# Performance work log

Measured on AMD Instinct MI355X. Metric: run time of the kernel, lower is better.

The kernel has to match this reference:

```python
import jax
import jax.numpy as jnp
from jax import lax

D_MODEL = 1024
BATCH = 8
SEQ = 2048
DEPTH = 2

N_MEM = 256
EXPAND = 2
D_INNER = EXPAND * D_MODEL
D_XATTN = D_INNER // 4
XATTN_HEADS = 4
XATTN_HEAD_DIM = D_XATTN // XATTN_HEADS
D_MIX = D_INNER - D_XATTN

MLSTM_HEADS = 4
MLSTM_HEAD_DIM = D_MIX // MLSTM_HEADS
MLSTM_CONV = 4
QKV_BLOCK = 4
N_QKV_BLOCKS = D_MIX // QKV_BLOCK
MLSTM_CHUNK = 64
ML_IN_W = D_MIX + D_XATTN + D_INNER

RWKV_HEAD_DIM = 64
RWKV_HEADS = D_MIX // RWKV_HEAD_DIM
DECAY_RANK = 64
ICLR_RANK = 64
VRES_RANK = 32
GATE_RANK = 128
RW_SHIFT_W = 3 * D_MIX + DECAY_RANK + ICLR_RANK + VRES_RANK + GATE_RANK
RW_IN_W = RW_SHIFT_W + D_XATTN + D_INNER

N_MLSTM = (DEPTH + 1) // 2
N_RWKV = DEPTH // 2

RMS_EPS = 1e-6
MHLN_EPS = 1e-5
RWKV_GN_EPS = 64e-5
L2_EPS = 1e-12


def rms_norm(x, g):
    xf = x.astype(jnp.float32)
    y = xf * lax.rsqrt(jnp.mean(xf * xf, axis=-1, keepdims=True) + RMS_EPS)
    return (y * g.astype(jnp.float32)).astype(x.dtype)


def head_norm(x, n_heads, eps):
    xf = x.astype(jnp.float32).reshape(x.shape[:-1] + (n_heads, -1))
    mu = jnp.mean(xf, axis=-1, keepdims=True)
    var = jnp.mean(jnp.square(xf - mu), axis=-1, keepdims=True)
    return ((xf - mu) * lax.rsqrt(var + eps)).reshape(x.shape)


def causal_dwconv(x, w, b):
    k_w, c = w.shape
    y = lax.conv_general_dilated(x, w[:, None, :].astype(x.dtype), window_strides=(1,),
                                 padding=[(k_w - 1, 0)], dimension_numbers=('NWC', 'WIO', 'NWC'),
                                 feature_group_count=c)
    return y + b.astype(x.dtype)


def blockdiag_linear(x, w):
    xb = x.reshape(x.shape[:-1] + w.shape[:2])
    return jnp.einsum('bsni,nio->bsno', xb, w.astype(x.dtype)).reshape(x.shape)


def token_shift_mix(p, mu):
    prev = jnp.pad(p, ((0, 0), (1, 0), (0, 0)))[:, :-1]
    return p + (prev - p) * mu.astype(p.dtype)


def mlstm_chunkwise(q, k, v, i_pre, logf):
    bsz, nh, seq, dh = q.shape
    n_chunks = seq // MLSTM_CHUNK

    def chunks(t):
        t = t.reshape(t.shape[:2] + (n_chunks, MLSTM_CHUNK) + t.shape[3:])
        return jnp.moveaxis(t, 2, 0)

    causal = jnp.tril(jnp.ones((MLSTM_CHUNK, MLSTM_CHUNK), dtype=bool))

    def step(carry, inp):
        c_st, n_st, m_st = carry
        qb, kb, vb, ib, fb = inp
        b = jnp.cumsum(fb, axis=-1)
        d_mat = jnp.where(causal, b[..., :, None] - b[..., None, :] + ib[..., None, :], -jnp.inf)
        inter = b + m_st[..., None]
        m_t = jnp.maximum(jnp.max(d_mat, axis=-1), inter)
        s = jnp.einsum('bhtd,bhsd->bhts', qb, kb) * jnp.exp(d_mat - m_t[..., None])
        g_in = jnp.exp(inter - m_t)
        num = jnp.einsum('bhts,bhse->bhte', s, vb) + g_in[..., None] * jnp.einsum('bhtd,bhde->bhte', qb, c_st)
        den = jnp.sum(s, axis=-1) + g_in * jnp.einsum('bhtd,bhd->bht', qb, n_st)
        h = num / jnp.maximum(jnp.abs(den), jnp.exp(-m_t))[..., None]
        b_last = b[..., -1]
        w_s = b_last[..., None] - b + ib
        m_new = jnp.maximum(b_last + m_st, jnp.max(w_s, axis=-1))
        kw = kb * jnp.exp(w_s - m_new[..., None])[..., None]
        g_old = jnp.exp(b_last + m_st - m_new)
        c_new = g_old[..., None, None] * c_st + jnp.einsum('bhsd,bhse->bhde', kw, vb)
        n_new = g_old[..., None] * n_st + jnp.sum(kw, axis=2)
        return (c_new, n_new, m_new), h

    init = (jnp.zeros((bsz, nh, dh, dh), jnp.float32), jnp.zeros((bsz, nh, dh), jnp.float32),
            jnp.zeros((bsz, nh), jnp.float32))
    _, hs = lax.scan(step, init, (chunks(q), chunks(k), chunks(v), chunks(i_pre), chunks(logf)))
    return jnp.moveaxis(hs, 0, 2).reshape(bsz, nh, seq, dh)


def mlstm_mixer(u, conv_w, conv_b, wq, wk, wv, w_gate, b_gate, mhn_g, skip):
    bsz, seq, _ = u.shape
    xc = jax.nn.silu(causal_dwconv(u, conv_w, conv_b))
    q = blockdiag_linear(xc, wq)
    k = blockdiag_linear(xc, wk)
    v = blockdiag_linear(u, wv)
    gates = (jnp.concatenate([q, k, v], axis=-1) @ w_gate.astype(u.dtype)).astype(jnp.float32) + b_gate
    i_pre = jnp.moveaxis(gates[..., :MLSTM_HEADS], -1, 1)
    logf = jax.nn.log_sigmoid(jnp.moveaxis(gates[..., MLSTM_HEADS:], -1, 1))

    def heads(t):
        return t.astype(jnp.float32).reshape(bsz, seq, MLSTM_HEADS, MLSTM_HEAD_DIM).transpose(0, 2, 1, 3)

    h = mlstm_chunkwise(heads(q), heads(k) * (MLSTM_HEAD_DIM ** -0.5), heads(v), i_pre, logf)
    h = h.transpose(0, 2, 1, 3).reshape(bsz, seq, D_MIX)
    h = head_norm(h, MLSTM_HEADS, MHLN_EPS) * mhn_g + skip * xc.astype(jnp.float32)
    return h, v


def wkv7_scan(r, w, k, v, a, b):
    bsz, _, nh, n = r.shape

    def step(state, inp):
        r_t, w_t, k_t, v_t, a_t, b_t = inp
        sa = jnp.einsum('bhij,bhj->bhi', state, a_t)
        state = (state * w_t[..., None, :] + sa[..., :, None] * b_t[..., None, :]
                 + v_t[..., :, None] * k_t[..., None, :])
        return state, jnp.einsum('bhij,bhj->bhi', state, r_t)

    s0 = jnp.zeros((bsz, nh, n, n), jnp.float32)
    xs = tuple(jnp.moveaxis(t, 1, 0) for t in (r, w, k, v, a, b))
    _, out = lax.scan(step, s0, xs)
    return jnp.moveaxis(out, 0, 1)


def rwkv7_mixer(p, v_first, w_lora2, w0, a_lora2, a0, v_lora2, v0, g_lora2, k_k, k_a, r_k, lnx_g, lnx_b):
    p = p.astype(jnp.float32)
    bsz, seq, _ = p.shape
    cuts = [D_MIX, 2 * D_MIX, 3 * D_MIX, 3 * D_MIX + DECAY_RANK, 3 * D_MIX + DECAY_RANK + ICLR_RANK,
            3 * D_MIX + DECAY_RANK + ICLR_RANK + VRES_RANK]
    r, k, v, wl, al, vl, gl = jnp.split(p, cuts, axis=-1)
    logw = -jax.nn.softplus(-(w0 + jnp.tanh(wl) @ w_lora2)) - 0.5
    decay = jnp.exp(-jnp.exp(logw))
    a = jax.nn.sigmoid(a0 + al @ a_lora2)
    v = v + (v_first.astype(jnp.float32) - v) * jax.nn.sigmoid(v0 + vl @ v_lora2)
    g = jax.nn.sigmoid(gl) @ g_lora2

    def heads(t):
        return t.reshape(bsz, seq, RWKV_HEADS, RWKV_HEAD_DIM)

    kk = heads(k * k_k)
    kk = kk / jnp.maximum(jnp.sqrt(jnp.sum(kk * kk, axis=-1, keepdims=True)), L2_EPS)
    k = k * (1.0 + (a - 1.0) * k_a)
    rh, kh, vh, ah = heads(r), heads(k), heads(v), heads(a)
    out = wkv7_scan(rh, heads(decay), kh, vh, -kk, kk * ah)
    out = head_norm(out.reshape(bsz, seq, D_MIX), RWKV_HEADS, RWKV_GN_EPS) * lnx_g + lnx_b
    bonus = jnp.sum(rh * kh * r_k, axis=-1, keepdims=True) * vh
    return (out + bonus.reshape(bsz, seq, D_MIX)) * g


def memory_attention(qm, mem_n, w_kv):
    bsz, seq, _ = qm.shape
    km, vm = jnp.split(mem_n @ w_kv.astype(mem_n.dtype), 2, axis=-1)
    q = qm.reshape(bsz, seq, XATTN_HEADS, XATTN_HEAD_DIM)
    km = km.reshape(bsz, -1, XATTN_HEADS, XATTN_HEAD_DIM)
    vm = vm.reshape(bsz, -1, XATTN_HEADS, XATTN_HEAD_DIM)
    s = jnp.einsum('bshd,bmhd->bhsm', q, km).astype(jnp.float32) * (XATTN_HEAD_DIM ** -0.5)
    pr = jax.nn.softmax(s, axis=-1)
    o = jnp.einsum('bhsm,bmhd->bshd', pr, vm.astype(jnp.float32))
    return o.reshape(bsz, seq, D_XATTN)


def setup_inputs(seed: int = 0) -> dict:
    key = jax.random.key(seed)
    ks = iter(jax.random.split(key, 48))
    f32 = jnp.float32

    def nrm(shape, scale):
        return jax.random.normal(next(ks), shape, f32) * scale

    def gain(shape):
        return 1.0 + nrm(shape, 0.02)

    x = nrm((BATCH, SEQ, D_MODEL), 1.0)
    mem = nrm((BATCH, N_MEM, D_MODEL), 1.0)
    norm_g = gain((DEPTH, D_MODEL))
    mem_norm_g = gain((DEPTH, D_MODEL))
    mem_kv_w = nrm((DEPTH, D_MODEL, 2 * D_XATTN), D_MODEL ** -0.5)
    w_out = nrm((DEPTH, D_INNER, D_MODEL), D_INNER ** -0.5)
    ml_w_in = nrm((N_MLSTM, D_MODEL, ML_IN_W), D_MODEL ** -0.5)
    ml_conv_w = nrm((N_MLSTM, MLSTM_CONV, D_MIX), MLSTM_CONV ** -0.5)
    ml_conv_b = nrm((N_MLSTM, D_MIX), 0.01)
    ml_wq = nrm((N_MLSTM, N_QKV_BLOCKS, QKV_BLOCK, QKV_BLOCK), QKV_BLOCK ** -0.5)
    ml_wk = nrm((N_MLSTM, N_QKV_BLOCKS, QKV_BLOCK, QKV_BLOCK), QKV_BLOCK ** -0.5)
    ml_wv = nrm((N_MLSTM, N_QKV_BLOCKS, QKV_BLOCK, QKV_BLOCK), QKV_BLOCK ** -0.5)
    ml_w_gate = nrm((N_MLSTM, 3 * D_MIX, 2 * MLSTM_HEADS), (3 * D_MIX) ** -0.5)
    fgate_bias = jnp.linspace(3.0, 6.0, MLSTM_HEADS, dtype=f32)
    ml_b_gate = jnp.concatenate([nrm((N_MLSTM, MLSTM_HEADS), 0.1),
                                 fgate_bias[None] + nrm((N_MLSTM, MLSTM_HEADS), 0.1)], axis=-1)
    ml_mhn_g = gain((N_MLSTM, D_MIX))
    ml_skip = gain((N_MLSTM, D_MIX))
    rw_w_in = nrm((N_RWKV, D_MODEL, RW_IN_W), D_MODEL ** -0.5)
    rw_mu = jax.random.uniform(next(ks), (N_RWKV, RW_SHIFT_W), f32, 0.0, 1.0)
    rw_w_lora2 = nrm((N_RWKV, DECAY_RANK, D_MIX), 0.5 * DECAY_RANK ** -0.5)
    chan = jnp.linspace(0.0, 1.0, D_MIX, dtype=f32)
    rw_w0 = (-6.5 + 5.0 * chan ** 0.85)[None] + nrm((N_RWKV, D_MIX), 0.1)
    rw_a_lora2 = nrm((N_RWKV, ICLR_RANK, D_MIX), 0.5 * ICLR_RANK ** -0.5)
    rw_a0 = nrm((N_RWKV, D_MIX), 0.1)
    rw_v_lora2 = nrm((N_RWKV, VRES_RANK, D_MIX), 0.5 * VRES_RANK ** -0.5)
    rw_v0 = 1.0 + nrm((N_RWKV, D_MIX), 0.1)
    rw_g_lora2 = nrm((N_RWKV, GATE_RANK, D_MIX), GATE_RANK ** -0.5)
    rw_k_k = 0.85 + nrm((N_RWKV, D_MIX), 0.02)
    rw_k_a = 1.0 + nrm((N_RWKV, D_MIX), 0.02)
    rw_r_k = -0.04 + nrm((N_RWKV, RWKV_HEADS, RWKV_HEAD_DIM), 0.02)
    rw_lnx_g = gain((N_RWKV, D_MIX))
    rw_lnx_b = nrm((N_RWKV, D_MIX), 0.01)
    final_g = gain((D_MODEL,))
    return {'x': x, 'mem': mem, 'norm_g': norm_g, 'mem_norm_g': mem_norm_g, 'mem_kv_w': mem_kv_w,
            'w_out': w_out, 'ml_w_in': ml_w_in, 'ml_conv_w': ml_conv_w, 'ml_conv_b': ml_conv_b,
            'ml_wq': ml_wq, 'ml_wk': ml_wk, 'ml_wv': ml_wv, 'ml_w_gate': ml_w_gate, 'ml_b_gate': ml_b_gate,
            'ml_mhn_g': ml_mhn_g, 'ml_skip': ml_skip, 'rw_w_in': rw_w_in, 'rw_mu': rw_mu,
            'rw_w_lora2': rw_w_lora2, 'rw_w0': rw_w0, 'rw_a_lora2': rw_a_lora2, 'rw_a0': rw_a0,
            'rw_v_lora2': rw_v_lora2, 'rw_v0': rw_v0, 'rw_g_lora2': rw_g_lora2, 'rw_k_k': rw_k_k,
            'rw_k_a': rw_k_a, 'rw_r_k': rw_r_k, 'rw_lnx_g': rw_lnx_g, 'rw_lnx_b': rw_lnx_b,
            'final_g': final_g}


# ... rest of the reference not shown
```

## Files before the change

kernel.hip:

```cpp
#include <hip/hip_runtime.h>
#include <cstdio>
#include <cstdint>

#define LAS __attribute__((address_space(3)))
typedef unsigned short bf16_t;
typedef short bf16x8 __attribute__((ext_vector_type(8)));
typedef short bf16x4 __attribute__((ext_vector_type(4)));
typedef float f32x4 __attribute__((ext_vector_type(4)));
typedef float f32x2 __attribute__((ext_vector_type(2)));
typedef unsigned u32x4 __attribute__((ext_vector_type(4)));
typedef unsigned u32x2 __attribute__((ext_vector_type(2)));

constexpr int NB = 8, SEQ = 2048, DM = 1024, NSEG = 4, SEGT = 512, MS = NB * SEGT;
constexpr int DMIX = 1536, DX = 512, DIN = 2048;
constexpr int ML_W = 4096, RW_SHIFT = 4896, RW_W = 7456;
constexpr int P1W = 5120, P2W = 2560;
constexpr size_t MiB = 1u << 20;
constexpr size_t OFF_WT0 = 0, OFF_WT1 = 8 * MiB, OFF_WO0T = 23 * MiB, OFF_WO1T = 27 * MiB, OFF_WKVT = 31 * MiB  ,
                 OFF_KMEM = 35 * MiB  , OFF_LORAT = 43 * MiB, OFF_MISC = 45 * MiB,
                 OFF_CST = 46 * MiB, OFF_NST = 65 * MiB, OFF_RST = 65 * MiB + 512 * 1024, OFF_H = 69 * MiB, OFF_VF = 77 * MiB,
                 OFF_SEG = 89 * MiB, OFF_MEMN = 248 * MiB;
constexpr size_t OFF_BAR = OFF_MISC, OFF_UTAIL = OFF_MISC + 64 * 1024, OFF_PTAIL = OFF_MISC + 256 * 1024;
constexpr size_t S0_P0 = 0, S0_Q = 32 * MiB, S0_K = 44 * MiB, S0_KT = 56 * MiB, S0_VT = 68 * MiB, S0_XC = 80 * MiB, S0_HRAW = 92 * MiB,
                 S0_YMEM = 116 * MiB, S0_Y = 120 * MiB, S0_GATE = 136 * MiB;
// ... 429 lines not shown
    for (int it = c.bid; it < MS / 8; it += c.G) {
        const int row0 = it * 8, b = row0 >> 9, tl0 = row0 & 511;
        __syncthreads();
        if (n < 384) {
            float um[3][4];
#pragma unroll
            for (int j = 1; j <= 3; ++j) { u32x2 raw = (u32x2){0u, 0u};
                if (tl0 - j >= 0) raw = *(const u32x2*)(P0 + (unsigned)((row0 - j) * ML_W + n * 4));
                else if (seg > 0) raw = *(const u32x2*)(UT + (unsigned)((b * 3 + (3 - j)) * DMIX + n * 4));
                um[3 - j][0] = bflo(raw.x); um[3 - j][1] = bfhi(raw.x); um[3 - j][2] = bflo(raw.y); um[3 - j][3] = bfhi(raw.y); }
            u32x2 nraw = *(const u32x2*)(P0 + (unsigned)(row0 * ML_W + n * 4));
#pragma unroll 1
            for (int tt = 0; tt < 8; ++tt) {
                const unsigned row = (unsigned)(row0 + tt);
                const u32x2 raw = nraw;
                if (tt + 1 < 8) nraw = *(const u32x2*)(P0 + (unsigned)((row + 1) * ML_W + n * 4));
                float u[4] = {bflo(raw.x), bfhi(raw.x), bflo(raw.y), bfhi(raw.y)}, xc[4], q[4], k[4], v[4];
                { int nn = n; asm volatile("" : "+v"(nn));
                  const f32x4 cb = *(const f32x4*)(p.ml_conv_b + nn * 4), c0 = *(const f32x4*)(p.ml_conv_w + nn * 4), c1 = *(const f32x4*)(p.ml_conv_w + DMIX + nn * 4),
                              c2 = *(const f32x4*)(p.ml_conv_w + 2 * DMIX + nn * 4), c3 = *(const f32x4*)(p.ml_conv_w + 3 * DMIX + nn * 4);
#pragma unroll
                  for (int i = 0; i < 4; ++i) { const float y = cb[i] + c0[i] * um[0][i] + c1[i] * um[1][i] + c2[i] * um[2][i] + c3[i] * u[i]; xc[i] = siluf_(y); } }
                const float ks = 0.05103103630798288f;
#pragma unroll
                for (int o = 0; o < 4; ++o) { q[o] = xc[0] * wq[0][o] + xc[1] * wq[1][o] + xc[2] * wq[2][o] + xc[3] * wq[3][o];
                    k[o] = (xc[0] * wk[0][o] + xc[1] * wk[1][o] + xc[2] * wk[2][o] + xc[3] * wk[3][o]) * ks;
                    v[o] = u[0] * wv[0][o] + u[1] * wv[1][o] + u[2] * wv[2][o] + u[3] * wv[3][o]; }
#pragma unroll
                for (int g = 0; g < 8; ++g) red[(tt * 8 + g) * 384 + n] = xc[0] * G12[0][g] + xc[1] * G12[1][g] + xc[2] * G12[2][g] + xc[3] * G12[3][g] + u[0] * G3[0][g] + u[1] * G3[1][g] + u[2] * G3[2][g] + u[3] * G3[3][g];
                u32x2 w; w.x = pk2(q[0], q[1]); w.y = pk2(q[2], q[3]); *(u32x2*)(Qb + (unsigned)(row * DMIX + n * 4)) = w;
                w.x = pk2(k[0], k[1]); w.y = pk2(k[2], k[3]); *(u32x2*)(Kb + (unsigned)(row * DMIX + n * 4)) = w;
                w.x = pk2(xc[0], xc[1]); w.y = pk2(xc[2], xc[3]); *(u32x2*)(XC + (unsigned)(row * DMIX + n * 4)) = w;
                w.x = pk2(v[0], v[1]); w.y = pk2(v[2], v[3]); *(u32x2*)(VF + (unsigned)(row * DMIX + n * 4)) = w;
#pragma unroll
                for (int o = 0; o < 4; ++o) { kst[(o * 384 + n) * 8 + tt] = f2bf(k[o]); vst[(o * 384 + n) * 8 + tt] = f2bf(v[o]); }
#pragma unroll
                for (int i = 0; i < 4; ++i) { um[0][i] = um[1][i]; um[1][i] = um[2][i]; um[2][i] = u[i]; }
            }
            const int hd = n / 96, dch = (n % 96) * 4;
#pragma unroll
            for (int o = 0; o < 4; ++o) { const unsigned off = (unsigned)(((b * 4 + hd) * 384 + dch + o) * SEGT + tl0);
                *(u32x4*)(KT + off) = *(const LAS u32x4*)(kst + (o * 384 + n) * 8); *(u32x4*)(VT + off) = *(const LAS u32x4*)(vst + (o * 384 + n) * 8); }
        }
        __syncthreads();
        { const int v = c.tid >> 3, part = c.tid & 7; float s = 0.f;
#pragma unroll 8
          for (int i = 0; i < 48; ++i) s += red[v * 384 + part * 48 + i];
          s += __shfl_xor(s, 1); s += __shfl_xor(s, 2); s += __shfl_xor(s, 4);
          if (part == 0) { const int tt = v >> 3, g = v & 7; const float gate = s + p.ml_b_gate[g];
              if (g < 4) IPRE[(b * 4 + g) * SEGT + tl0 + tt] = gate; else LOGF[(b * 4 + g - 4) * SEGT + tl0 + tt] = -softplusf_(-gate); } }
    }
}

__device__ __forceinline__ void attn_item(const P& p, const Ctx& c, int layer, int it, const bf16_t* Qp, int ldq, bf16_t* YM) {
    const int b = it >> 3, head = (it >> 1) & 3, qb = it & 1;
    const bf16_t* Kg = (const bf16_t*)(p.ws + OFF_KMEM + (size_t)layer * 4 * MiB) + (size_t)(b * 256) * 512 + head * 128;
    const bf16_t* Vg = (const bf16_t*)(p.ws + OFF_KMEM + (size_t)layer * 4 * MiB + 2 * MiB) + (size_t)(head * 128) * 2048 + b * 256;
    LAS bf16_t* Ks = (LAS bf16_t*)c.lds;
    LAS bf16_t* Vs = Ks + 256 * 136;
    const int l15 = c.lane & 15, quad = c.lane >> 4;
    __syncthreads();
#pragma unroll
    for (int r = 0; r < 8; ++r) { const int id = c.tid + 512 * r; { const int i = id >> 4, c8 = (id & 15) * 8; *(LAS u32x4*)(Ks + i * 136 + c8) = *(const u32x4*)(Kg + (size_t)i * 512 + c8); }
        { const int i = id >> 5, c8 = (id & 31) * 8; *(LAS u32x4*)(Vs + i * 264 + c8) = *(const u32x4*)(Vg + (size_t)i * 2048 + c8); } }
    __syncthreads();
#pragma unroll 1
    for (int pass = 0; pass < 2; ++pass) {
        const int row0 = b * SEGT + qb * 256 + c.wv * 32 + pass * 16;
        bf16x8 qf[4];
#pragma unroll
        for (int kk = 0; kk < 4; ++kk) qf[kk] = *(const bf16x8*)(Qp + (size_t)(row0 + l15) * ldq + head * 128 + kk * 32 + quad * 8);
        f32x4 acc[16];
#pragma unroll
        for (int mt = 0; mt < 16; ++mt) { acc[mt] = (f32x4){0.f, 0.f, 0.f, 0.f};
#pragma unroll
            for (int kk = 0; kk < 4; ++kk) { const bf16x8 a = *(const LAS bf16x8*)(Ks + (mt * 16 + l15) * 136 + kk * 32 + quad * 8); acc[mt] = mfma16(a, qf[kk], acc[mt]); }
            if ((mt & 3) == 3) __builtin_amdgcn_sched_barrier(0); }
        float mx = -1e30f;
#pragma unroll
        for (int mt = 0; mt < 16; ++mt)
#pragma unroll
            for (int j = 0; j < 4; ++j) mx = fmaxf(mx, acc[mt][j]);
        mx = fmaxf(mx, __shfl_xor(mx, 16)); mx = fmaxf(mx, __shfl_xor(mx, 32));
        const float sc = 0.08838834764831845f * 1.4426950408889634f; float sm = 0.f;
#pragma unroll
        for (int mt = 0; mt < 16; ++mt)
#pragma unroll
            for (int j = 0; j < 4; ++j) { const float e = exp2f((acc[mt][j] - mx) * sc); acc[mt][j] = e; sm += e; }
        sm += __shfl_xor(sm, 16); sm += __shfl_xor(sm, 32);
        const float inv = frcp(sm);
        bf16x8 pa[8];
#pragma unroll
        for (int kp = 0; kp < 8; ++kp) {
            u32x4 aw; aw.x = pk2(acc[2 * kp][0] * inv, acc[2 * kp][1] * inv); aw.y = pk2(acc[2 * kp][2] * inv, acc[2 * kp][3] * inv);
            aw.z = pk2(acc[2 * kp + 1][0] * inv, acc[2 * kp + 1][1] * inv); aw.w = pk2(acc[2 * kp + 1][2] * inv, acc[2 * kp + 1][3] * inv);
            __builtin_memcpy(&pa[kp], &aw, 16); }
        __builtin_amdgcn_sched_barrier(0);
        f32x4 o[8];
#pragma unroll
        for (int nt = 0; nt < 8; ++nt) o[nt] = (f32x4){0.f, 0.f, 0.f, 0.f};
#pragma unroll
        for (int kp = 0; kp < 8; ++kp) {
            const bf16x8 a = pa[kp];
#pragma unroll
            for (int nt = 0; nt < 8; ++nt) { const LAS bf16_t* vp = Vs + (nt * 16 + l15) * 264 + 2 * kp * 16 + quad * 4;
                const u32x2 lo = *(const LAS u32x2*)vp, hi = *(const LAS u32x2*)(vp + 16); u32x4 bw = (u32x4){lo.x, lo.y, hi.x, hi.y}; bf16x8 bfr; __builtin_memcpy(&bfr, &bw, 16);
                o[nt] = mfma16(a, bfr, o[nt]); }
            __builtin_amdgcn_sched_barrier(0);
        }
#pragma unroll
        for (int nt = 0; nt < 8; ++nt)
#pragma unroll
            for (int j = 0; j < 4; ++j) YM[(size_t)(row0 + quad * 4 + j) * DX + head * 128 + nt * 16 + l15] = f2bf(o[nt][j]);
    }
}

__device__ __forceinline__ void mlstm_item(const P& p, const Ctx& c, int seg, int w, bool save) {
    const int b = w / 24, h = (w / 6) & 3, sl = w % 6;
    const bf16_t* Qb = (const bf16_t*)(c.seg + S0_Q); const bf16_t* Kb = (const bf16_t*)(c.seg + S0_K); const bf16_t* KT = (const bf16_t*)(c.seg + S0_KT); const bf16_t* VT = (const bf16_t*)(c.seg + S0_VT);
    const float* IPRE = (const float*)(c.seg + S0_GATE); const float* LOGF = IPRE + 32 * SEGT;
    bf16_t* HR = (bf16_t*)(c.seg + S0_HRAW);
    float* CST = (float*)(p.ws + OFF_CST) + (size_t)w * 64 * 384; float* NST = (float*)(p.ws + OFF_NST) + (size_t)w * 384;
    LAS bf16_t* Cimg = (LAS bf16_t*)c.lds;
    LAS bf16_t* Qs = Cimg + 64 * 392;
    LAS bf16_t* Ks = Qs + 64 * 136;
    LAS bf16_t* KTs = Ks + 64 * 136;
    LAS bf16_t* VTs = KTs + 128 * 72;
    LAS bf16_t* VWs = VTs + 64 * 72;
    LAS bf16_t* Sp = VWs + 64 * 72;
    LAS float* fl = (LAS float*)(Sp + 64 * 72);
    LAS float* bcum = fl; LAS float* ipr = fl + 64; LAS float* wgt = fl + 128; LAS float* gin = fl + 192; LAS float* qn = fl + 256; LAS float* rden = fl + 320;
    LAS float* gtotp = fl + 384; LAS float* nold = fl + 400; LAS float* nnew = fl + 800;
    const int l15c = c.lane & 15, quadc = c.lane >> 4, e16 = c.wv & 3, par = c.wv >> 2;
    f32x4 C[12];
    __syncthreads();
    if (seg > 0) {
#pragma unroll
        for (int j = 0; j < 12; ++j)
#pragma unroll
            for (int jj = 0; jj < 4; ++jj) C[j][jj] = CST[(size_t)(e16 * 16 + quadc * 4 + jj) * 384 + (2 * j + par) * 16 + l15c];
        if (c.tid < 384) nold[c.tid] = NST[c.tid];
    } else {
#pragma unroll
        for (int j = 0; j < 12; ++j) C[j] = (f32x4){0.f, 0.f, 0.f, 0.f};
        if (c.tid < 384) nold[c.tid] = 0.f;
    }
    u32x4 pq[2], pk[2], pt[2], pvt; float plf = 0.f, pip = 0.f;
    auto gl_piece = [&](int ch, int pp, int tidv) {
#pragma unroll
        for (int r = 0; r < 2; ++r) { const int id = tidv + 512 * r;
            { const int i = id >> 4, c8 = (id & 15) * 8; const size_t go = ((size_t)b * SEGT + ch * 64 + i) * DMIX + h * 384 + pp * 128 + c8; pq[r] = *(const u32x4*)(Qb + go); pk[r] = *(const u32x4*)(Kb + go); }
            { const int dd = id >> 3, c8 = (id & 7) * 8; pt[r] = *(const u32x4*)(KT + ((size_t)(b * 4 + h) * 384 + pp * 128 + dd) * SEGT + ch * 64 + c8); } } };
    auto gl_chunk = [&](int ch, int tidv) { const int i = tidv >> 3, c8 = (tidv & 7) * 8;
        pvt = *(const u32x4*)(VT + ((size_t)(b * 4 + h) * 384 + sl * 64 + i) * SEGT + ch * 64 + c8);
        if (c.wv == 0) { plf = LOGF[(b * 4 + h) * SEGT + ch * 64 + c.lane]; pip = IPRE[(b * 4 + h) * SEGT + ch * 64 + c.lane]; } };
    { int t0 = c.tid; asm volatile("" : "+v"(t0)); gl_chunk(0, t0); gl_piece(0, 0, t0); }
#pragma unroll 1
    for (int ch = 0; ch < 8; ++ch) {
        const int tl0 = ch * 64; const size_t row0 = (size_t)b * SEGT + tl0;
        int tidv = c.tid, l15 = l15c, quad = quadc;
        asm volatile("" : "+v"(tidv), "+v"(l15), "+v"(quad));
        lds_barrier();
        if (c.wv == 0) {
            float bc = plf;
#pragma unroll
            for (int o = 1; o < 64; o <<= 1) { const float t = __shfl_up(bc, o); if (c.lane >= o) bc += t; }
// ... 261 lines not shown
    f32x2 S0a, S0b, S1a, S1b;
    if (seg > 0) { const f32x4 s0 = *(const f32x4*)(RST + (2 * rp) * 64 + cq * 4), s1 = *(const f32x4*)(RST + (2 * rp + 1) * 64 + cq * 4);
        S0a = (f32x2){s0[0], s0[1]}; S0b = (f32x2){s0[2], s0[3]}; S1a = (f32x2){s1[0], s1[1]}; S1b = (f32x2){s1[2], s1[3]}; }
    else { S0a = S0b = S1a = S1b = (f32x2){0.f, 0.f}; }
    const int e4 = c.tid * 4, stt = e4 >> 6, scc = e4 & 63;
    f32x4 gw; u32x2 ga, gb, gk, gq, gv; f32x4 gbr;
    auto gload = [&](int blk) { const size_t go = ((size_t)b * SEGT + blk * TB + stt) * DMIX + hh * 64 + scc;
        gw = *(const f32x4*)(SW + go); ga = *(const u32x2*)(SA + go); gb = *(const u32x2*)(SB + go); gk = *(const u32x2*)(SK + go); gq = *(const u32x2*)(SQ + go); gv = *(const u32x2*)(SV + go);
        if (c.tid < TB) gbr = *(const f32x4*)(BRKR + (((size_t)b * SEGT + blk * TB + c.tid) * 24 + hh) * 4); };
    auto lstore = [&](int buf) { LAS float* r = L0 + buf * (TB * REC) + stt * REC + scc;
        *(LAS f32x4*)(r) = gw; *(LAS f32x4*)(r + 64) = (f32x4){bflo(ga.x), bfhi(ga.x), bflo(ga.y), bfhi(ga.y)}; *(LAS f32x4*)(r + 128) = (f32x4){bflo(gb.x), bfhi(gb.x), bflo(gb.y), bfhi(gb.y)};
        *(LAS f32x4*)(r + 192) = (f32x4){bflo(gk.x), bfhi(gk.x), bflo(gk.y), bfhi(gk.y)}; *(LAS f32x4*)(r + 256) = (f32x4){bflo(gq.x), bfhi(gq.x), bflo(gq.y), bfhi(gq.y)};
        *(LAS f32x4*)(r + 320) = (f32x4){bflo(gv.x), bfhi(gv.x), bflo(gv.y), bfhi(gv.y)};
        if (c.tid < TB) { LAS float* q = L0 + buf * (TB * REC) + c.tid * REC + 384; *(LAS f32x2*)q = (f32x2){gbr[0], gbr[1]}; } };
    __syncthreads();
    gload(0); lstore(0);
    __syncthreads();
#pragma unroll 1
    for (int blk = 0; blk < SEGT / TB; ++blk) {
        const int buf = blk & 1;
        if (blk + 1 < SEGT / TB) gload(blk + 1);
        const LAS float* base = L0 + buf * (TB * REC);
        const size_t rowb = (size_t)b * SEGT + blk * TB;
        f32x4 nw4 = *(const LAS f32x4*)(base + cq * 4), na4 = *(const LAS f32x4*)(base + 64 + cq * 4), nb4 = *(const LAS f32x4*)(base + 128 + cq * 4), nk4 = *(const LAS f32x4*)(base + 192 + cq * 4), nq4 = *(const LAS f32x4*)(base + 256 + cq * 4);
        f32x2 nv2 = *(const LAS f32x2*)(base + 320 + 2 * rp), nbk = *(const LAS f32x2*)(base + 384);
#pragma unroll 2
        for (int tt = 0; tt < TB; ++tt) {
            const f32x4 w4 = nw4, a4 = na4, b4 = nb4, k4 = nk4, q4 = nq4; const f32x2 v2 = nv2, bk = nbk;
            { const LAS float* r = base + (tt + 1 < TB ? tt + 1 : tt) * REC;
              nw4 = *(const LAS f32x4*)(r + cq * 4); na4 = *(const LAS f32x4*)(r + 64 + cq * 4); nb4 = *(const LAS f32x4*)(r + 128 + cq * 4); nk4 = *(const LAS f32x4*)(r + 192 + cq * 4); nq4 = *(const LAS f32x4*)(r + 256 + cq * 4);
              nv2 = *(const LAS f32x2*)(r + 320 + 2 * rp); nbk = *(const LAS f32x2*)(r + 384); }
            const f32x2 wa = (f32x2){w4[0], w4[1]}, wb = (f32x2){w4[2], w4[3]}, aa = (f32x2){a4[0], a4[1]}, ab = (f32x2){a4[2], a4[3]}, ba = (f32x2){b4[0], b4[1]}, bb = (f32x2){b4[2], b4[3]};
            const f32x2 ka = (f32x2){k4[0], k4[1]}, kb = (f32x2){k4[2], k4[3]}, qa = (f32x2){q4[0], q4[1]}, qb = (f32x2){q4[2], q4[3]};
            f32x2 t0 = S0a * aa + S0b * ab, t1 = S0a * qa + S0b * qb, t2 = S1a * aa + S1b * ab, t3 = S1a * qa + S1b * qb;
            float pa0 = t0.x + t0.y, pt0 = t1.x + t1.y, pa1 = t2.x + t2.y, pt1 = t3.x + t3.y;
            row16_allsum4(pa0, pa1, pt0, pt1);
            const f32x2 pa0v = (f32x2){pa0, pa0}, pa1v = (f32x2){pa1, pa1}, v0v = (f32x2){v2.x, v2.x}, v1v = (f32x2){v2.y, v2.y};
            S0a = S0a * wa + pa0v * ba + v0v * ka; S0b = S0b * wb + pa0v * bb + v0v * kb;
            S1a = S1a * wa + pa1v * ba + v1v * ka; S1b = S1b * wb + pa1v * bb + v1v * kb;
            if (cq == 0) { const f32x2 y = (f32x2){pt0 + pa0 * bk.x + v2.x * bk.y, pt1 + pa1 * bk.x + v2.y * bk.y};
                *(f32x2*)(O + (rowb + tt) * DMIX + hh * 64 + 2 * rp) = y; }
        }
        if (blk + 1 < SEGT / TB) lstore(buf ^ 1);
        __syncthreads();
    }
    if (!save) return;
    *(f32x4*)(RST + (2 * rp) * 64 + cq * 4) = (f32x4){S0a.x, S0a.y, S0b.x, S0b.y}; *(f32x4*)(RST + (2 * rp + 1) * 64 + cq * 4) = (f32x4){S1a.x, S1a.y, S1b.x, S1b.y};
}

__device__ __forceinline__ void rwkv_chunk_item(const P& p, const Ctx& c, int seg, int w, bool save) {
    const int b = w / 24, hh = w % 24;
    const bf16_t* SA = (const bf16_t*)(c.seg + S1_A); const bf16_t* SB = (const bf16_t*)(c.seg + S1_B); const bf16_t* SK = (const bf16_t*)(c.seg + S1_K);
    const bf16_t* SR = (const bf16_t*)(c.seg + S1_Q); const bf16_t* SV = (const bf16_t*)(c.seg + S1_V); const float* GTB = (const float*)(c.seg + S1_W);
    bf16_t* O = (bf16_t*)(c.seg + S1_O); float* RST = (float*)(p.ws + OFF_RST) + (size_t)w * 4096;
    constexpr int O_EA = 0  , O_EB = 4608  , O_EBT = 9216  , O_UV = 14336  ,
                  O_MT1 = 19456  , O_NT = 20736  , O_MABT = 22016  ,
                  O_GT = 23296  , OPB = 23552;
    LAS unsigned char* OB = c.lds;
    LAS bf16_t* S0I = (LAS bf16_t*)(c.lds + 2 * OPB);
    LAS float* XF = (LAS float*)(c.lds + 2 * OPB + 9216);
    const int l15c = c.lane & 15, quadc = c.lane >> 4;
    f32x4 S[2];
#pragma unroll
    for (int x = 0; x < 2; ++x) { const int ti = c.wv * 2 + x, mt = ti >> 2, nt = ti & 3;
#pragma unroll
        for (int jj = 0; jj < 4; ++jj) S[x][jj] = (seg > 0) ? RST[(mt * 16 + quadc * 4 + jj) * 64 + nt * 16 + l15c] : 0.f; }
    unsigned ga = 0, gb = 0, gk = 0, gr = 0, gv = 0; float gg = 1.f;
    auto gload = [&](int ch, int tidv) { const int t = tidv >> 5, j0 = (tidv & 31) * 2; const size_t go = ((size_t)b * SEGT + ch * 16 + t) * DMIX + hh * 64 + j0;
        ga = *(const unsigned*)(SA + go); gb = *(const unsigned*)(SB + go); gk = *(const unsigned*)(SK + go); gr = *(const unsigned*)(SR + go); gv = *(const unsigned*)(SV + go);
        if (tidv < 64) gg = GTB[((size_t)(b * 32 + ch) * 24 + hh) * 64 + tidv]; };
    auto lstore = [&](int pb, int tidv) { const int t = tidv >> 5, j0 = (tidv & 31) * 2;
        LAS bf16_t* EA = (LAS bf16_t*)(OB + pb * OPB + O_EA); LAS bf16_t* EB = (LAS bf16_t*)(OB + pb * OPB + O_EB); LAS bf16_t* EBT = (LAS bf16_t*)(OB + pb * OPB + O_EBT);
        LAS bf16_t* UV = (LAS bf16_t*)(OB + pb * OPB + O_UV); LAS float* GT = (LAS float*)(OB + pb * OPB + O_GT);
        *(LAS unsigned*)(EA + t * 72 + j0) = ga; *(LAS unsigned*)(EA + (16 + t) * 72 + j0) = gr;
        *(LAS unsigned*)(EB + t * 72 + j0) = gb; *(LAS unsigned*)(EB + (16 + t) * 72 + j0) = gk;
        EBT[j0 * 40 + t] = (bf16_t)(gb & 0xFFFFu); EBT[(j0 + 1) * 40 + t] = (bf16_t)(gb >> 16); EBT[j0 * 40 + 16 + t] = (bf16_t)(gk & 0xFFFFu); EBT[(j0 + 1) * 40 + 16 + t] = (bf16_t)(gk >> 16);
        UV[j0 * 40 + 16 + t] = (bf16_t)(gv & 0xFFFFu); UV[(j0 + 1) * 40 + 16 + t] = (bf16_t)(gv >> 16); UV[j0 * 40 + t] = 0; UV[(j0 + 1) * 40 + t] = 0;
        if (tidv < 64) GT[tidv] = gg; };
    auto gtile = [&](int pb, int l15, int quad) {
        LAS bf16_t* EA = (LAS bf16_t*)(OB + pb * OPB + O_EA); LAS bf16_t* EB = (LAS bf16_t*)(OB + pb * OPB + O_EB);
        LAS bf16_t* MT1 = (LAS bf16_t*)(OB + pb * OPB + O_MT1); LAS bf16_t* NT = (LAS bf16_t*)(OB + pb * OPB + O_NT); LAS float* MABT = (LAS float*)(OB + pb * OPB + O_MABT);
        const int sb = c.wv >> 1, tb = c.wv & 1; f32x4 g = (f32x4){0.f, 0.f, 0.f, 0.f};
#pragma unroll
        for (int kk = 0; kk < 2; ++kk) g = mfma16(*(const LAS bf16x8*)(EB + (sb * 16 + l15) * 72 + kk * 32 + quad * 8), *(const LAS bf16x8*)(EA + (tb * 16 + l15) * 72 + kk * 32 + quad * 8), g);
#pragma unroll
        for (int jj = 0; jj < 4; ++jj) { const int s2 = quad * 4 + jj, tt = l15; const float v = g[jj];
            if (tb == 0) { const float m = (s2 < tt) ? v : 0.f; if (sb == 0) { MABT[tt * 20 + s2] = m; MT1[tt * 40 + s2] = 0; } else MT1[tt * 40 + 16 + s2] = f2bf(m); }
            else { const float m = (s2 <= tt) ? v : 0.f; NT[tt * 40 + sb * 16 + s2] = f2bf(m); } } };
    auto simg = [&](int l15, int quad) {
#pragma unroll
        for (int x = 0; x < 2; ++x) { const int ti = c.wv * 2 + x, mt = ti >> 2, nt = ti & 3;
#pragma unroll
            for (int jj = 0; jj < 4; ++jj) S0I[(mt * 16 + quad * 4 + jj) * 72 + nt * 16 + l15] = f2bf(S[x][jj]); } };
    __syncthreads();
    { int t0 = c.tid; asm volatile("" : "+v"(t0)); gload(0, t0); lstore(0, t0); simg(l15c, quadc); }
    lds_barrier();
    if (c.wv < 4) gtile(0, l15c, quadc);
    { int t1 = c.tid; asm volatile("" : "+v"(t1)); gload(1, t1); }
    const int mtq = c.wv & 3;
#pragma unroll 1
    for (int ch = 0; ch < SEGT / 16; ++ch) {
        const int pb = ch & 1;
        int tidv = c.tid, l15 = l15c, quad = quadc; asm volatile("" : "+v"(tidv), "+v"(l15), "+v"(quad));
        LAS bf16_t* EA = (LAS bf16_t*)(OB + pb * OPB + O_EA); LAS bf16_t* EBT = (LAS bf16_t*)(OB + pb * OPB + O_EBT); LAS bf16_t* UV = (LAS bf16_t*)(OB + pb * OPB + O_UV);
        LAS bf16_t* MT1 = (LAS bf16_t*)(OB + pb * OPB + O_MT1); LAS bf16_t* NT = (LAS bf16_t*)(OB + pb * OPB + O_NT); LAS float* MABT = (LAS float*)(OB + pb * OPB + O_MABT); LAS float* GT = (LAS float*)(OB + pb * OPB + O_GT);
        lds_barrier();
        f32x4 Zt = (f32x4){0.f, 0.f, 0.f, 0.f};
        if (c.wv >= 4) {
            f32x4 Xt = (f32x4){0.f, 0.f, 0.f, 0.f};
#pragma unroll
            for (int kk = 0; kk < 2; ++kk) { const bf16x8 a = *(const LAS bf16x8*)(S0I + (mtq * 16 + l15) * 72 + kk * 32 + quad * 8);
                Xt = mfma16(a, *(const LAS bf16x8*)(EA + l15 * 72 + kk * 32 + quad * 8), Xt); Zt = mfma16(a, *(const LAS bf16x8*)(EA + (16 + l15) * 72 + kk * 32 + quad * 8), Zt); }
            Xt = mfma16(*(const LAS bf16x8*)(UV + (mtq * 16 + l15) * 40 + quad * 8), *(const LAS bf16x8*)(MT1 + l15 * 40 + quad * 8), Xt);
#pragma unroll
            for (int jj = 0; jj < 4; ++jj) XF[(mtq * 16 + quad * 4 + jj) * 17 + l15] = Xt[jj];
        }
        lds_barrier();
        if (ch + 1 < SEGT / 16) lstore(pb ^ 1, tidv);
        if (ch + 2 < SEGT / 16) gload(ch + 2, tidv);
        if (c.wv == 0) {
            float u[16];
#pragma unroll
            for (int tt = 0; tt < 16; ++tt) { float acc = XF[c.lane * 17 + tt];
#pragma unroll
                for (int s4 = 0; s4 < (tt + 3) / 4; ++s4) { const f32x4 m = *(const LAS f32x4*)(MABT + tt * 20 + s4 * 4);
#pragma unroll
                    for (int e = 0; e < 4; ++e) if (s4 * 4 + e < tt) acc += u[s4 * 4 + e] * m[e]; }
                u[tt] = acc; }
            *(LAS u32x4*)(UV + c.lane * 40) = (u32x4){pk2(u[0], u[1]), pk2(u[2], u[3]), pk2(u[4], u[5]), pk2(u[6], u[7])};
            *(LAS u32x4*)(UV + c.lane * 40 + 8) = (u32x4){pk2(u[8], u[9]), pk2(u[10], u[11]), pk2(u[12], u[13]), pk2(u[14], u[15])};
        }
        lds_barrier();
        if (c.wv >= 4) {
            Zt = mfma16(*(const LAS bf16x8*)(UV + (mtq * 16 + l15) * 40 + quad * 8), *(const LAS bf16x8*)(NT + l15 * 40 + quad * 8), Zt);
            *(u32x2*)(O + ((size_t)b * SEGT + ch * 16 + l15) * DMIX + hh * 64 + mtq * 16 + quad * 4) = (u32x2){pk2(Zt[0], Zt[1]), pk2(Zt[2], Zt[3])};
        }
#pragma unroll
        for (int x = 0; x < 2; ++x) { const int ti = c.wv * 2 + x, mt = ti >> 2, nt = ti & 3;
            S[x] = mfma16(*(const LAS bf16x8*)(UV + (mt * 16 + l15) * 40 + quad * 8), *(const LAS bf16x8*)(EBT + (nt * 16 + l15) * 40 + quad * 8), S[x]);
            const float gt = GT[nt * 16 + l15];
#pragma unroll
            for (int jj = 0; jj < 4; ++jj) S[x][jj] *= gt; }
        simg(l15, quad);
        if (c.wv < 4 && ch + 1 < SEGT / 16) gtile(pb ^ 1, l15, quad);
    }
    if (!save) return;
#pragma unroll
    for (int x = 0; x < 2; ++x) { const int ti = c.wv * 2 + x, mt = ti >> 2, nt = ti & 3;
#pragma unroll
        for (int jj = 0; jj < 4; ++jj) RST[(mt * 16 + quadc * 4 + jj) * 64 + nt * 16 + l15c] = S[x][jj]; }
}

__device__ __forceinline__ void phase_b3(const P& p, const Ctx& c) {
    const bf16_t* O = (const bf16_t*)(c.seg + S1_O); const bf16_t* P2 = (const bf16_t*)(c.seg + S1_P2); const bf16_t* SV = (const bf16_t*)(c.seg + S1_V); const bf16_t* SG = (const bf16_t*)(c.seg + S1_G);
    const float* BRKR = (const float*)(c.seg + S1_BRKR); const bf16_t* YM = (const bf16_t*)(c.seg + S1_YMEM); bf16_t* Y = (bf16_t*)(c.seg + S1_Y);
    for (int r = c.bid * 8 + c.wv; r < MS; r += c.G * 8) {
#pragma unroll
        for (int ps = 0; ps < 3; ++ps) {
            const int hh = ps * 8 + (c.lane >> 3), ch = hh * 64 + (c.lane & 7) * 8;
            const u32x4 orr = *(const u32x4*)(O + (size_t)r * DMIX + ch);
            float v[8] = {bflo(orr.x), bfhi(orr.x), bflo(orr.y), bfhi(orr.y), bflo(orr.z), bfhi(orr.z), bflo(orr.w), bfhi(orr.w)}; float s = 0.f, s2 = 0.f;
#pragma unroll
            for (int j = 0; j < 8; ++j) { s += v[j]; s2 += v[j] * v[j]; }
            s += __shfl_xor(s, 1); s2 += __shfl_xor(s2, 1); s += __shfl_xor(s, 2); s2 += __shfl_xor(s2, 2); s += __shfl_xor(s, 4); s2 += __shfl_xor(s2, 4);
            const float mean = s * (1.0f / 64.0f), var = fmaxf(s2 * (1.0f / 64.0f) - mean * mean, 0.f), rs = rsqrtf(var + 64e-5f);
            const float rkr = BRKR[((size_t)r * 24 + hh) * 4 + 2];
            const u32x4 vr = *(const u32x4*)(SV + (size_t)r * DMIX + ch), gr = *(const u32x4*)(SG + (size_t)r * DMIX + ch), zr = *(const u32x4*)(P2 + (size_t)r * P2W + 512 + ch);
            const float vv[8] = {bflo(vr.x), bfhi(vr.x), bflo(vr.y), bfhi(vr.y), bflo(vr.z), bfhi(vr.z), bflo(vr.w), bfhi(vr.w)};
            const float gg[8] = {bflo(gr.x), bfhi(gr.x), bflo(gr.y), bfhi(gr.y), bflo(gr.z), bfhi(gr.z), bflo(gr.w), bfhi(gr.w)};
            const float zz[8] = {bflo(zr.x), bfhi(zr.x), bflo(zr.y), bfhi(zr.y), bflo(zr.z), bfhi(zr.z), bflo(zr.w), bfhi(zr.w)};
            float y[8];
#pragma unroll
            for (int j = 0; j < 8; ++j) { const float t = ((v[j] - mean) * rs * p.rw_lnx_g[ch + j] + p.rw_lnx_b[ch + j] + rkr * vv[j]) * gg[j]; y[j] = t * siluf_(zz[j]); }
            *(u32x4*)(Y + (size_t)r * DIN + ch) = (u32x4){pk2(y[0], y[1]), pk2(y[2], y[3]), pk2(y[4], y[5]), pk2(y[6], y[7])};
        }
        { const int cm = c.lane * 8; const u32x4 mr = *(const u32x4*)(YM + (size_t)r * DX + cm), zr = *(const u32x4*)(P2 + (size_t)r * P2W + 512 + DMIX + cm);
          const float mm[8] = {bflo(mr.x), bfhi(mr.x), bflo(mr.y), bfhi(mr.y), bflo(mr.z), bfhi(mr.z), bflo(mr.w), bfhi(mr.w)};
          const float zz[8] = {bflo(zr.x), bfhi(zr.x), bflo(zr.y), bfhi(zr.y), bflo(zr.z), bfhi(zr.z), bflo(zr.w), bfhi(zr.w)};
          float y[8];
#pragma unroll
          for (int j = 0; j < 8; ++j) y[j] = mm[j] * siluf_(zz[j]);
          *(u32x4*)(Y + (size_t)r * DIN + DMIX + cm) = (u32x4){pk2(y[0], y[1]), pk2(y[2], y[3]), pk2(y[4], y[5]), pk2(y[6], y[7])}; }
    }
}

__device__ __forceinline__ bool fresh_ctx(Ctx& c, P& p, unsigned char* ws0) { int t = threadIdx.x; asm volatile("" : "+v"(t)); c.tid = t; c.wv = __builtin_amdgcn_readfirstlane(t >> 6); c.lane = t & 63;
    int bb = (int)blockIdx.x, gg = (int)gridDim.x; asm volatile("" : "+s"(bb), "+s"(gg)); c.bid = bb; c.G = gg;
#if defined(__HIP_DEVICE_COMPILE__)
    { typedef const __attribute__((address_space(4))) unsigned long long* KP; KP kp = (KP)__builtin_amdgcn_kernarg_segment_ptr(); asm volatile("" : "+s"(kp));
      typedef __attribute__((address_space(1))) char* GP; char** dst = (char**)&p;
#pragma unroll
      for (int i = 0; i < (int)(sizeof(P) / 8); ++i) dst[i] = (char*)(GP)(kp[i]); }
#endif
    size_t z = 0; asm volatile("" : "+s"(z)); p.ws = ws0 + z; c.seg = ws0 + z + OFF_SEG;
    return true; }
__global__ __launch_bounds__(512) void fwd_megakernel(P p_arg) {
    P p = p_arg;
    extern __shared__ __attribute__((aligned(16))) unsigned char shm[];
    LAS unsigned char* lds = (LAS unsigned char*)shm;
    Ctx c; c.tid = threadIdx.x; c.wv = threadIdx.x >> 6; c.lane = threadIdx.x & 63; c.G = gridDim.x; c.bid = blockIdx.x; c.lds = lds; c.seg = p.ws + OFF_SEG;
    volatile LAS unsigned* st = (volatile LAS unsigned*)(lds + LDS_BYTES - 16);
    if (c.tid == 0) { st[0] = 0u; st[1] = 0u; }
    __syncthreads();
    const XcdBarrier xb = xcd_barrier_post((unsigned*)(p.ws + OFF_BAR), st);
#define GSYNC() do { XcdBarrier _xl = xb; size_t _zz = 0; asm volatile("" : "+s"(_zz)); _xl.bar = xb.bar + _zz; _xl.x = xb_xcc_id();     \
        xcd_barrier(_xl); if (RK == 20) { for (int _q = 1; _q < RN; ++_q) xcd_barrier(_xl); } } while (0)
#ifndef RK
#define RK -1
#endif
#ifndef RN
#define RN 1
#endif
#define NREP(k) ((k) == RK ? RN : 1)
#define PH(k) for (int _r = 0; _r < NREP(k); ++_r) if (fresh_ctx(c, p, p_arg.ws))
#define LASTREP(k) (_r + 1 == NREP(k))
    PH(0) phase0(p, c);
    PH(1) phase_apre(p, c, 0, c.bid, c.G);
    GSYNC();
    for (int seg = 0; seg < NSEG; ++seg) {
        PH(2) { SchedA0 S; S.ws = p.ws; S.seg = c.seg; S.G = c.G; S.c = c.bid; S.nextra = (seg == 0) ? 64 : 0;
          pg8::gemm_phase<pg8::EpiBf, SchedA0>(lds, c.tid, 1024, 1024, S, pg8::EpiBf{}); }
        GSYNC();
        PH(3) phase_a1(p, c, seg);
        GSYNC();
        for (int it0 = c.bid; it0 < 256; it0 += c.G) {
            const int xq = it0 & 7, yq = it0 >> 3; const int it = (yq < 24) ? ((xq * 4 + yq / 6) * 6 + yq % 6) : (192 + (yq - 24) * 8 + xq);
            if (it < 192) { PH(4) mlstm_item(p, c, seg, it, LASTREP(4)); }
            else { PH(5) attn_item(p, c, 0, it - 192, (const bf16_t*)(c.seg + S0_P0) + DMIX, ML_W, (bf16_t*)(c.seg + S0_YMEM)); }
        }
        GSYNC();
        PH(6) phase_a3(p, c, seg);
        GSYNC();
        PH(7) { SchedOut S; S.Y = (const char*)(c.seg + S0_Y); S.W = (const char*)(p.ws + OFF_WO0T); S.slab = (char*)(c.seg + S0_SLAB); S.G = c.G; S.c = c.bid;
          pg8::gemm_phase<pg8::EpiBf, SchedOut>(lds, c.tid, DIN, 512, S, pg8::EpiBf{}); }
        GSYNC();
        PH(8) phase_a5(p, c, seg);
        GSYNC();
        PH(9) { SchedB0 S; S.ws = p.ws; S.seg = c.seg; S.G = c.G; S.c = c.bid;
          pg8::gemm_phase<pg8::EpiBf, SchedB0>(lds, c.tid, 1024, 1024, S, pg8::EpiBf{}); }
        GSYNC();
        PH(10) phase_b1(p, c, seg);
        GSYNC();
        for (int it = c.bid; it < 256; it += c.G) {
            if (it < 192) { PH(11) rwkv_chunk_item(p, c, seg, it, LASTREP(11)); }
            else { PH(5) attn_item(p, c, 1, it - 192, (const bf16_t*)(c.seg + S1_P2), P2W, (bf16_t*)(c.seg + S1_YMEM));
                   if (c.G == 256) { PH(1) if (seg + 1 < NSEG) phase_apre(p, c, seg + 1, it - 192, 64); } }
        }
        GSYNC();
        PH(12) phase_b3(p, c);
        GSYNC();
        PH(13) { SchedOut S; S.Y = (const char*)(c.seg + S1_Y); S.W = (const char*)(p.ws + OFF_WO1T); S.slab = (char*)(c.seg + S1_SLAB); S.G = c.G; S.c = c.bid;
          pg8::gemm_phase<pg8::EpiBf, SchedOut>(lds, c.tid, DIN, 512, S, pg8::EpiBf{}); }
        GSYNC();
        PH(14) phase_b5(p, c, seg);
        if (c.G != 256) { PH(1) if (seg + 1 < NSEG) phase_apre(p, c, seg + 1, c.bid, c.G); GSYNC(); }
    }
}

extern "C" void kernel_launch(void* const* d_in, const int* in_sizes, int n_in, void* d_out, int out_size, void* d_ws, size_t ws_size, hipStream_t stream) {
    static int grid = 0;
    if (grid == 0) {
        int dev = 0, cus = 0, per_cu = 0;
        if (hipGetDevice(&dev) != hipSuccess || hipDeviceGetAttribute(&cus, hipDeviceAttributeMultiprocessorCount, dev) != hipSuccess) { grid = -1; return; }
        if (hipFuncSetAttribute((const void*)fwd_megakernel, hipFuncAttributeMaxDynamicSharedMemorySize, LDS_BYTES) != hipSuccess) { fprintf(stderr, "hipFuncSetAttribute failed\n"); grid = -1; return; }
        if (hipOccupancyMaxActiveBlocksPerMultiprocessor(&per_cu, (const void*)fwd_megakernel, 512, LDS_BYTES) != hipSuccess || per_cu < 1) { fprintf(stderr, "occupancy query: %d\n", per_cu); }
        (void)hipGetLastError();
        grid = cus;
        if (n_in != 31 || ws_size < 256 * MiB) { fprintf(stderr, "unexpected n_in %d / ws %zu\n", n_in, ws_size); grid = -1; return; }
    }
    if (grid < 0) return;
    (void)hipMemsetAsync((char*)d_ws + OFF_BAR, 0, XCD_BAR_WORDS * 4, stream);
    P p{};
    const float** f = (const float**)&p;
    for (int i = 0; i < 31; ++i) f[i] = (const float*)d_in[i];
    p.out = (float*)d_out; p.ws = (unsigned char*)d_ws;
    fwd_megakernel<<<dim3(grid), dim3(512), LDS_BYTES, stream>>>(p);
}
```

Measured before the change: 2.058 ms.

## Fuse RWKV group-norm/gating epilogue and attention gating into chunk and attention items

Removes the separate phase_b3 pass and its grid-wide sync. The RWKV chunk item now stages its output tile in LDS and applies group norm, the r·k·v bonus, the g gate and the silu(z) gate, writing straight into the Y buffer. The finish for each chunk is overlapped with the next chunk's compute on the idle waves. The memory-attention item likewise applies the silu(z) gate and writes into the Y buffer's tail columns, so the intermediate O and YMEM round trips go away. The cost is extra LDS use, more register pressure in the chunk loop, and some added per-iteration work on the lower waves.

```diff
diff --git a/kernel.hip b/kernel.hip
--- a/kernel.hip
+++ b/kernel.hip
@@ -505,7 +505,7 @@
     }
 }
 
-__device__ __forceinline__ void attn_item(const P& p, const Ctx& c, int layer, int it, const bf16_t* Qp, int ldq, bf16_t* YM) {
+__device__ __forceinline__ void attn_item(const P& p, const Ctx& c, int layer, int it, const bf16_t* Qp, int ldq, bf16_t* YM, int ldy, const bf16_t* Zp, int ldz) {
     const int b = it >> 3, head = (it >> 1) & 3, qb = it & 1;
     const bf16_t* Kg = (const bf16_t*)(p.ws + OFF_KMEM + (size_t)layer * 4 * MiB) + (size_t)(b * 256) * 512 + head * 128;
     const bf16_t* Vg = (const bf16_t*)(p.ws + OFF_KMEM + (size_t)layer * 4 * MiB + 2 * MiB) + (size_t)(head * 128) * 2048 + b * 256;
@@ -564,7 +564,9 @@
 #pragma unroll
         for (int nt = 0; nt < 8; ++nt)
 #pragma unroll
-            for (int j = 0; j < 4; ++j) YM[(size_t)(row0 + quad * 4 + j) * DX + head * 128 + nt * 16 + l15] = f2bf(o[nt][j]);
+            for (int j = 0; j < 4; ++j) { const size_t rr = (size_t)(row0 + quad * 4 + j); const int cc = head * 128 + nt * 16 + l15; float ov = o[nt][j];
+                if (Zp) ov *= siluf_(bf2f(Zp[rr * ldz + cc]));
+                YM[rr * ldy + cc] = f2bf(ov); }
     }
 }
 
@@ -932,13 +934,14 @@
     const int b = w / 24, hh = w % 24;
     const bf16_t* SA = (const bf16_t*)(c.seg + S1_A); const bf16_t* SB = (const bf16_t*)(c.seg + S1_B); const bf16_t* SK = (const bf16_t*)(c.seg + S1_K);
     const bf16_t* SR = (const bf16_t*)(c.seg + S1_Q); const bf16_t* SV = (const bf16_t*)(c.seg + S1_V); const float* GTB = (const float*)(c.seg + S1_W);
-    bf16_t* O = (bf16_t*)(c.seg + S1_O); float* RST = (float*)(p.ws + OFF_RST) + (size_t)w * 4096;
+    bf16_t* Y = (bf16_t*)(c.seg + S1_Y); const bf16_t* SG = (const bf16_t*)(c.seg + S1_G); const bf16_t* P2 = (const bf16_t*)(c.seg + S1_P2); const float* BRKR = (const float*)(c.seg + S1_BRKR); float* RST = (float*)(p.ws + OFF_RST) + (size_t)w * 4096;
     constexpr int O_EA = 0  , O_EB = 4608  , O_EBT = 9216  , O_UV = 14336  ,
                   O_MT1 = 19456  , O_NT = 20736  , O_MABT = 22016  ,
                   O_GT = 23296  , OPB = 23552;
     LAS unsigned char* OB = c.lds;
     LAS bf16_t* S0I = (LAS bf16_t*)(c.lds + 2 * OPB);
     LAS float* XF = (LAS float*)(c.lds + 2 * OPB + 9216);
+    LAS float* YB = (LAS float*)(c.lds + 2 * OPB + 9216 + 4352);
     const int l15c = c.lane & 15, quadc = c.lane >> 4;
     f32x4 S[2];
 #pragma unroll
@@ -972,6 +975,20 @@
         for (int x = 0; x < 2; ++x) { const int ti = c.wv * 2 + x, mt = ti >> 2, nt = ti & 3;
 #pragma unroll
             for (int jj = 0; jj < 4; ++jj) S0I[(mt * 16 + quad * 4 + jj) * 72 + nt * 16 + l15] = f2bf(S[x][jj]); } };
+    const int et = (c.tid >> 4) & 15, eg = c.tid & 15; const int ech = hh * 64 + eg * 4;
+    const f32x4 elg = *(const f32x4*)(p.rw_lnx_g + ech), elb = *(const f32x4*)(p.rw_lnx_b + ech);
+    u32x2 e_g = (u32x2){0u, 0u}, e_z = e_g, e_v = e_g; float e_rkr = 0.f;
+    auto eload = [&](int ch) { const size_t rr = (size_t)b * SEGT + ch * 16 + et;
+        e_g = *(const u32x2*)(SG + rr * DMIX + ech); e_v = *(const u32x2*)(SV + rr * DMIX + ech); e_z = *(const u32x2*)(P2 + rr * P2W + 512 + ech); e_rkr = BRKR[(rr * 24 + hh) * 4 + 2]; };
+    auto efinish = [&](int ch) { const f32x4 o4 = *(const LAS f32x4*)(YB + et * 68 + eg * 4);
+        float s1 = (o4[0] + o4[1]) + (o4[2] + o4[3]), s2 = (o4[0] * o4[0] + o4[1] * o4[1]) + (o4[2] * o4[2] + o4[3] * o4[3]);
+        s1 = dpp_add<0xB1>(s1); s2 = dpp_add<0xB1>(s2); s1 = dpp_add<0x4E>(s1); s2 = dpp_add<0x4E>(s2); s1 = dpp_add<0x141>(s1); s2 = dpp_add<0x141>(s2); s1 = dpp_add<0x140>(s1); s2 = dpp_add<0x140>(s2);
+        const float mean = s1 * (1.0f / 64.0f), var = fmaxf(s2 * (1.0f / 64.0f) - mean * mean, 0.f), rs = rsqrtf(var + 64e-5f);
+        const float gg[4] = {bflo(e_g.x), bfhi(e_g.x), bflo(e_g.y), bfhi(e_g.y)}, vv[4] = {bflo(e_v.x), bfhi(e_v.x), bflo(e_v.y), bfhi(e_v.y)}, zz[4] = {bflo(e_z.x), bfhi(e_z.x), bflo(e_z.y), bfhi(e_z.y)};
+        float y[4];
+#pragma unroll
+        for (int j = 0; j < 4; ++j) y[j] = ((o4[j] - mean) * rs * elg[j] + elb[j] + e_rkr * vv[j]) * gg[j] * siluf_(zz[j]);
+        *(u32x2*)(Y + ((size_t)b * SEGT + ch * 16 + et) * DIN + ech) = (u32x2){pk2(y[0], y[1]), pk2(y[2], y[3])}; };
     __syncthreads();
     { int t0 = c.tid; asm volatile("" : "+v"(t0)); gload(0, t0); lstore(0, t0); simg(l15c, quadc); }
     lds_barrier();
@@ -986,6 +1003,7 @@
         LAS bf16_t* MT1 = (LAS bf16_t*)(OB + pb * OPB + O_MT1); LAS bf16_t* NT = (LAS bf16_t*)(OB + pb * OPB + O_NT); LAS float* MABT = (LAS float*)(OB + pb * OPB + O_MABT); LAS float* GT = (LAS float*)(OB + pb * OPB + O_GT);
         lds_barrier();
         f32x4 Zt = (f32x4){0.f, 0.f, 0.f, 0.f};
+        if (c.wv < 4 && ch > 0) efinish(ch - 1);
         if (c.wv >= 4) {
             f32x4 Xt = (f32x4){0.f, 0.f, 0.f, 0.f};
 #pragma unroll
@@ -1013,8 +1031,8 @@
         lds_barrier();
         if (c.wv >= 4) {
             Zt = mfma16(*(const LAS bf16x8*)(UV + (mtq * 16 + l15) * 40 + quad * 8), *(const LAS bf16x8*)(NT + l15 * 40 + quad * 8), Zt);
-            *(u32x2*)(O + ((size_t)b * SEGT + ch * 16 + l15) * DMIX + hh * 64 + mtq * 16 + quad * 4) = (u32x2){pk2(Zt[0], Zt[1]), pk2(Zt[2], Zt[3])};
-        }
+            *(LAS f32x4*)(YB + l15 * 68 + mtq * 16 + quad * 4) = Zt;
+        } else eload(ch);
 #pragma unroll
         for (int x = 0; x < 2; ++x) { const int ti = c.wv * 2 + x, mt = ti >> 2, nt = ti & 3;
             S[x] = mfma16(*(const LAS bf16x8*)(UV + (mt * 16 + l15) * 40 + quad * 8), *(const LAS bf16x8*)(EBT + (nt * 16 + l15) * 40 + quad * 8), S[x]);
@@ -1024,6 +1042,8 @@
         simg(l15, quad);
         if (c.wv < 4 && ch + 1 < SEGT / 16) gtile(pb ^ 1, l15, quad);
     }
+    lds_barrier();
+    if (c.wv < 4) efinish(SEGT / 16 - 1);
     if (!save) return;
 #pragma unroll
     for (int x = 0; x < 2; ++x) { const int ti = c.wv * 2 + x, mt = ti >> 2, nt = ti & 3;
@@ -1106,7 +1126,7 @@
         for (int it0 = c.bid; it0 < 256; it0 += c.G) {
             const int xq = it0 & 7, yq = it0 >> 3; const int it = (yq < 24) ? ((xq * 4 + yq / 6) * 6 + yq % 6) : (192 + (yq - 24) * 8 + xq);
             if (it < 192) { PH(4) mlstm_item(p, c, seg, it, LASTREP(4)); }
-            else { PH(5) attn_item(p, c, 0, it - 192, (const bf16_t*)(c.seg + S0_P0) + DMIX, ML_W, (bf16_t*)(c.seg + S0_YMEM)); }
+            else { PH(5) attn_item(p, c, 0, it - 192, (const bf16_t*)(c.seg + S0_P0) + DMIX, ML_W, (bf16_t*)(c.seg + S0_YMEM), DX, nullptr, 0); }
         }
         GSYNC();
         PH(6) phase_a3(p, c, seg);
@@ -1123,11 +1143,9 @@
         GSYNC();
         for (int it = c.bid; it < 256; it += c.G) {
             if (it < 192) { PH(11) rwkv_chunk_item(p, c, seg, it, LASTREP(11)); }
-            else { PH(5) attn_item(p, c, 1, it - 192, (const bf16_t*)(c.seg + S1_P2), P2W, (bf16_t*)(c.seg + S1_YMEM));
+            else { PH(5) attn_item(p, c, 1, it - 192, (const bf16_t*)(c.seg + S1_P2), P2W, (bf16_t*)(c.seg + S1_Y) + DMIX, DIN, (const bf16_t*)(c.seg + S1_P2) + 512 + DMIX, P2W);
                    if (c.G == 256) { PH(1) if (seg + 1 < NSEG) phase_apre(p, c, seg + 1, it - 192, 64); } }
         }
-        GSYNC();
-        PH(12) phase_b3(p, c);
         GSYNC();
         PH(13) { SchedOut S; S.Y = (const char*)(c.seg + S1_Y); S.W = (const char*)(p.ws + OFF_WO1T); S.slab = (char*)(c.seg + S1_SLAB); S.G = c.G; S.c = c.bid;
           pg8::gemm_phase<pg8::EpiBf, SchedOut>(lds, c.tid, DIN, 512, S, pg8::EpiBf{}); }
```

After: 2.014 ms. 2.2% less time.
